# Kernel tuning notes

Measured on AMD Instinct MI355X. Metric: run time of the kernel, lower is better.

Reference implementation:

```python
import math
import jax
import jax.numpy as jnp
from jax import lax

D_MODEL = 1024
BATCH = 2
SEQ = 8192
DEPTH = 2

GRID_W = 64
CTX_LEN = 256

F32 = jnp.float32
NORM_EPS = 1e-6

DN_ALPHA = (2.0 * DEPTH) ** 0.25
DN_BETA = (8.0 * DEPTH) ** -0.25

MLA_HEADS = 8
MLA_NOPE = 64
MLA_ROPE = 32
MLA_V = 64
MLA_Q_LORA = 384
MLA_KV_LORA = 256
MLA_SCALE = (MLA_NOPE + MLA_ROPE) ** -0.5
ROPE_BASE = 10000.0
Q_BLOCK = 128

S5_WIDTH = 512
S5_GROUP = 16
S5_GROUPS = S5_WIDTH // S5_GROUP
S5_STATE = 64
S5_DT_MIN = 1e-3
S5_DT_MAX = 1e-1

EVEN_IN = MLA_Q_LORA + MLA_KV_LORA + MLA_ROPE + S5_WIDTH
EVEN_MIX = MLA_HEADS * MLA_V + S5_WIDTH

HG_HEADS = 8
HG_DK = 128
HG_DV = D_MODEL // HG_HEADS
HG_WIDTH = HG_HEADS * HG_DK
HG_VWIDTH = HG_HEADS * HG_DV
HG_IN = 3 * HG_WIDTH + 2 * HG_VWIDTH
HG_CHUNK = 64

FFN_HIDDEN = 2816
CONV_WIDTH = 3

N_EVEN = (DEPTH + 1) // 2
N_ODD = DEPTH // 2


def _layer_norm(x, g, b):
    xf = x.astype(F32)
    mu = jnp.mean(xf, -1, keepdims=True)
    var = jnp.mean(jnp.square(xf - mu), -1, keepdims=True)
    y = (xf - mu) * lax.rsqrt(var + NORM_EPS)
    return (y * g.astype(F32) + b.astype(F32)).astype(x.dtype)


def _rms_norm(x, g):
    xf = x.astype(F32)
    y = xf * lax.rsqrt(jnp.mean(jnp.square(xf), -1, keepdims=True) + NORM_EPS)
    return (y * g.astype(F32)).astype(x.dtype)


def _axial_rope_tables(length):
    rows = length // GRID_W
    row = jnp.repeat(jnp.arange(rows, dtype=F32), GRID_W)
    col = jnp.tile(jnp.arange(GRID_W, dtype=F32), rows)
    n_freq = MLA_ROPE // 4
    inv = ROPE_BASE ** (-jnp.arange(n_freq, dtype=F32) / n_freq)
    ar = row[:, None] * inv
    ac = col[:, None] * inv
    ang = jnp.concatenate([ar, ar, ac, ac], axis=-1)
    return jnp.cos(ang), jnp.sin(ang)


def _rope(x, cos, sin):
    xs = x.reshape(x.shape[:-1] + (2, 2, MLA_ROPE // 4))
    rot = jnp.stack([-xs[..., 1, :], xs[..., 0, :]], axis=-2).reshape(x.shape)
    return (x * cos + rot * sin).astype(x.dtype)


def _mla_qkv(cq, ckv, kr, q_norm, w_uq, kv_norm, w_ukv, rope):
    b, l = cq.shape[:2]
    q = (_rms_norm(cq, q_norm) @ w_uq).reshape(b, l, MLA_HEADS, MLA_NOPE + MLA_ROPE)
    kv = (_rms_norm(ckv, kv_norm) @ w_ukv).reshape(b, l, MLA_HEADS, MLA_NOPE + MLA_V)
    q_nope, q_rope = q[..., :MLA_NOPE], q[..., MLA_NOPE:]
    k_nope, v = kv[..., :MLA_NOPE], kv[..., MLA_NOPE:]
    if rope is not None:
        cos, sin = rope
        q_rope = _rope(q_rope, cos[:, None], sin[:, None])
        kr = _rope(kr, cos, sin)
    q = jnp.concatenate([q_nope, q_rope], -1)
    k = jnp.concatenate([k_nope, jnp.broadcast_to(kr[:, :, None, :], (b, l, MLA_HEADS, MLA_ROPE))], -1)
    return q, k, v


def _softmax_attend(q, k, v):
    s = jnp.einsum('bqhd,bkhd->bhqk', q, k, preferred_element_type=F32) * MLA_SCALE
    p = jax.nn.softmax(s, axis=-1).astype(v.dtype)
    return jnp.einsum('bhqk,bkhd->bqhd', p, v)


def _blocked_attend(q, k, v):
    b, l, h, d = q.shape
    qb = q.reshape(b, l // Q_BLOCK, Q_BLOCK, h, d).transpose(1, 0, 2, 3, 4)
    ob = lax.map(lambda qq: _softmax_attend(qq, k, v), qb)
    return ob.transpose(1, 0, 2, 3, 4).reshape(b, l, h, v.shape[-1])


def _s5_discretize(lam_re, lam_im, log_dt, b_re, b_im):
    lam_re, lam_im = lam_re.astype(F32), lam_im.astype(F32)
    dt = jnp.exp(log_dt.astype(F32))[:, None]
    mag = jnp.exp(lam_re * dt)
    lb_re = mag * jnp.cos(lam_im * dt)
    lb_im = mag * jnp.sin(lam_im * dt)
    den = lam_re * lam_re + lam_im * lam_im
    nr = lb_re - 1.0
    fr = (nr * lam_re + lb_im * lam_im) / den
    fi = (lb_im * lam_re - nr * lam_im) / den
    b_re, b_im = b_re.astype(F32), b_im.astype(F32)
    bb_re = fr[..., None] * b_re - fi[..., None] * b_im
    bb_im = fr[..., None] * b_im + fi[..., None] * b_re
    return lb_re, lb_im, bb_re, bb_im


def _s5_combine(e1, e2):
    a1r, a1i, b1r, b1i = e1
    a2r, a2i, b2r, b2i = e2
    return (a2r * a1r - a2i * a1i,
            a2r * a1i + a2i * a1r,
            a2r * b1r - a2i * b1i + b2r,
            a2r * b1i + a2i * b1r + b2i)


def _s5_states(u, lb_re, lb_im, bb_re, bb_im, h0):
    x_re = jnp.einsum('blgp,gnp->blgn', u, bb_re)
    x_im = jnp.einsum('blgp,gnp->blgn', u, bb_im)
    if h0 is not None:
        h_re, h_im = h0
        x_re = x_re.at[:, 0].add(lb_re * h_re - lb_im * h_im)
        x_im = x_im.at[:, 0].add(lb_re * h_im + lb_im * h_re)
    a_re = jnp.broadcast_to(lb_re, x_re.shape)
    a_im = jnp.broadcast_to(lb_im, x_im.shape)
    _, _, s_re, s_im = lax.associative_scan(_s5_combine, (a_re, a_im, x_re, x_im), axis=1)
    return s_re, s_im


def _s5_bidirectional(u, disc, c_re, c_im, h0s, need_out):
    y = None
    finals = []
    for d in range(2):
        ud = u if d == 0 else jnp.flip(u, 1)
        s_re, s_im = _s5_states(ud, *disc[d], None if h0s is None else h0s[d])
        finals.append((s_re[:, -1], s_im[:, -1]))
        if need_out:
            yd = (jnp.einsum('blgn,gpn->blgp', s_re, c_re[d].astype(F32))
                  - jnp.einsum('blgn,gpn->blgp', s_im, c_im[d].astype(F32)))
            yd = yd if d == 0 else jnp.flip(yd, 1)
            y = yd if y is None else y + yd
    return y, finals


def _even_mixer(u_ctx, u_lat, w_in, q_norm, w_uq, kv_norm, w_ukv, lam_re, lam_im, log_dt,
                b_re, b_im, c_re, c_im, d_skip, w_glu, w_out, need_ctx):
    cuts = [MLA_Q_LORA, MLA_Q_LORA + MLA_KV_LORA, MLA_Q_LORA + MLA_KV_LORA + MLA_ROPE]
    cq_c, ckv_c, kr_c, s_c = jnp.split(u_ctx @ w_in, cuts, axis=-1)
    cq_l, ckv_l, kr_l, s_l = jnp.split(u_lat @ w_in, cuts, axis=-1)
    b, l = u_lat.shape[:2]
    lc = u_ctx.shape[1]
    rope = _axial_rope_tables(l)
    q_c, k_c, v_c = _mla_qkv(cq_c, ckv_c, kr_c, q_norm, w_uq, kv_norm, w_ukv, None)
    q_l, k_l, v_l = _mla_qkv(cq_l, ckv_l, kr_l, q_norm, w_uq, kv_norm, w_ukv, rope)
    k_all = jnp.concatenate([k_c, k_l], axis=1)
    v_all = jnp.concatenate([v_c, v_l], axis=1)
    att_l = _blocked_attend(q_l, k_all, v_all).reshape(b, l, MLA_HEADS * MLA_V)
    disc = [_s5_discretize(lam_re[d], lam_im[d], log_dt[d], b_re[d], b_im[d]) for d in range(2)]
    us_c = s_c.astype(F32).reshape(b, lc, S5_GROUPS, S5_GROUP)
    us_l = s_l.astype(F32).reshape(b, l, S5_GROUPS, S5_GROUP)
    ys_c, fin_c = _s5_bidirectional(us_c, disc, c_re, c_im, None, need_ctx)
    ys_l, _ = _s5_bidirectional(us_l, disc, c_re, c_im, fin_c, True)
    d_g = d_skip.astype(F32).reshape(S5_GROUPS, S5_GROUP)

    def s5_out(y, us):
        z = (y + d_g * us).reshape(us.shape[0], us.shape[1], S5_WIDTH)
        z = jax.nn.gelu(z).astype(u_lat.dtype)
        return z * jax.nn.sigmoid(z @ w_glu)

    y_lat = jnp.concatenate([att_l, s5_out(ys_l, us_l)], -1) @ w_out
    y_ctx = None
    if need_ctx:
        att_c = _softmax_attend(q_c, k_c, v_c).reshape(b, lc, MLA_HEADS * MLA_V)
        y_ctx = jnp.concatenate([att_c, s5_out(ys_c, us_c)], -1) @ w_out
    return y_ctx, y_lat


def _hgrn_chunk_scan(q, k, v, logf, s0):
    b, l, h, _ = q.shape
    nc = l // HG_CHUNK

    def to_chunks(t):
        return t.reshape(b, nc, HG_CHUNK, h, t.shape[-1]).transpose(1, 0, 3, 2, 4)

    tri = jnp.tril(jnp.ones((HG_CHUNK, HG_CHUNK), dtype=bool))[:, :, None]

    def step(state, xs):
        qc, kc, vc, gc = xs
        cum = jnp.cumsum(gc, axis=-2)
        last = cum[..., -1:, :]
        dec = jnp.exp(jnp.where(tri, cum[..., :, None, :] - cum[..., None, :, :], -jnp.inf))
        scores = jnp.einsum('bhtk,bhsk,bhtsk->bhts', qc, kc, dec)
        o = (jnp.einsum('bhts,bhsv->bhtv', scores, vc)
             + jnp.einsum('bhtk,bhkv->bhtv', qc * jnp.exp(cum), state))
        state = (jnp.exp(last)[..., 0, :, None] * state
                 + jnp.einsum('bhsk,bhsv->bhkv', kc * jnp.exp(last - cum), vc))
        return state, o

    s_fin, o = lax.scan(step, s0, (to_chunks(q), to_chunks(k), to_chunks(v), to_chunks(logf)))
    o = o.transpose(1, 0, 3, 2, 4).reshape(b, l, h, v.shape[-1])
    return o, s_fin


def _hgrn_final_state(k, v, logf):
    tail = jnp.flip(jnp.cumsum(jnp.flip(logf, 1), axis=1), 1) - logf
    return jnp.einsum('blhk,blhv->bhkv', k * jnp.exp(tail), v)


def _odd_mixer(u_ctx, u_lat, w_in, lb, norm_g, w_out, need_ctx):
    cuts = [HG_WIDTH, 2 * HG_WIDTH, 3 * HG_WIDTH, 3 * HG_WIDTH + HG_VWIDTH]

    def prep(u):
        bb, ll = u.shape[:2]
        q, ff, fb, i, g = jnp.split(u @ w_in, cuts, axis=-1)
        heads = lambda t: t.astype(F32).reshape(bb, ll, HG_HEADS, -1)
        dirs = []
        for d, fpre in enumerate((ff, fb)):
            lbd = lb[d].reshape(HG_HEADS, HG_DK)
            f = lbd + (1.0 - lbd) * jax.nn.sigmoid(heads(fpre))
            dirs.append((1.0 - f, jnp.log(f)))
        return heads(q), heads(i), g, dirs

    q_c, v_c, g_c, dirs_c = prep(u_ctx)
    q_l, v_l, g_l, dirs_l = prep(u_lat)
    ident = lambda t: t
    flip = lambda t: jnp.flip(t, 1)
    o_c = None
    o_l = None
    for d in range(2):
        fl = ident if d == 0 else flip
        k_c, lf_c = dirs_c[d]
        k_l, lf_l = dirs_l[d]
        if need_ctx:
            s0 = jnp.zeros((u_ctx.shape[0], HG_HEADS, HG_DK, HG_DV), F32)
            oc, s_c = _hgrn_chunk_scan(fl(q_c), fl(k_c), fl(v_c), fl(lf_c), s0)
# ... rest of the reference not shown
```

## Files before the change

### kernel.hip

```cpp
#include <hip/hip_runtime.h>
#include <cstdio>
#include <cstdint>
#include <cmath>
namespace pg8 {
#define PG8_LAS __attribute__((address_space(3)))
typedef unsigned short bf16_t;
typedef short bf16x8 __attribute__((ext_vector_type(8)));
typedef float f32x4 __attribute__((ext_vector_type(4)));
typedef unsigned u32x4 __attribute__((ext_vector_type(4)));
constexpr int BM = 256, BK = 64, HALF = 128, HTB = HALF * BK * 2  , STAGE_BYTES = 8 * HTB, NXCD = 8, WGM = 8;

__host__ __device__ __forceinline__ int lds_byte(int r, int c) { const int st = (r >> 4) * 2 + (c >> 5), rr = r & 15, cc = c & 31, ob = rr * 64 + cc * 2; return st * 1024 + (ob ^ (((ob >> 9) & 1) << 5)); }
__host__ __device__ __forceinline__ void stage_rc(int b, int& R, int& C) { const int st = b / 1024, sb = b % 1024, swz = sb ^ (((sb >> 9) & 1) << 5); R = (st >> 1) * 16 + swz / 64; C = (st & 1) * 32 + (swz % 64) / 2; }
__host__ __device__ __forceinline__ int perm32(int rho) { const int n = rho >> 4, i = rho & 15; return 8 * (i >> 2) + 4 * n + (i & 3); }

struct Unit { int pm, pn; };
struct Gemm { const bf16_t* A; const bf16_t* Bt; int M, N, K, lda, ldb; };

struct StaticOrder {
    int nM, nN, nwg, G, c;
    __host__ __device__ void init(int M, int N, int G_, int c_) { nM = M / BM; nN = N / BM; nwg = nM * nN; G = G_; c = c_; }
    __host__ __device__ bool next(int i, Unit& u) const {
        const long L = (long)i * G + c; if (L >= nwg) return false;
        int wgid = (int)L; { const int q = nwg / NXCD, r = nwg % NXCD, xcd = wgid % NXCD, off = wgid / NXCD; wgid = (xcd < r ? xcd * (q + 1) : r * (q + 1) + (xcd - r) * q) + off; }
// ... 297 lines not shown
        } else {
            XB_SPIN(xb_ld(&bar[XB_XGEN(b.x)]) == gen, bar);
            __builtin_amdgcn_fence(__ATOMIC_ACQUIRE, "agent");
            asm volatile("s_waitcnt vmcnt(0)" ::: "memory");
        }
    }
    __syncthreads();
}


struct Frame {
    LAS unsigned char* lds;
    int tid, lane, wave, vcu, G;
};
constexpr int PTR_OFF = LDSCTL_OFF + 1024;
__device__ __forceinline__ const float* inp(const Frame& F, int i) {
    const LAS unsigned* p = (const LAS unsigned*)(F.lds + PTR_OFF) + 2 * i;
    const unsigned lo = __builtin_amdgcn_readfirstlane(p[0]), hi = __builtin_amdgcn_readfirstlane(p[1]);
    return (const float*)(const GAS float*)(((unsigned long long)hi << 32) | lo);
}
__device__ __forceinline__ unsigned char* ws_(const Frame& F) { return (unsigned char*)inp(F, 31); }
__device__ __forceinline__ float* out_(const Frame& F) { return (float*)inp(F, 32); }
__device__ __forceinline__ int modrow_of(int m) { return m < TL ? (m >> 13) : 2; }
__device__ __forceinline__ const float* xin_row(const Frame& F, int m) { return m < TL ? inp(F, 0) + (size_t)m * D : inp(F, 2) + (size_t)(m - TL) * D; }
__device__ __forceinline__ float* xres_row(const Frame& F, int m) { return m < TL ? out_(F) + (size_t)m * D : (float*)(ws_(F) + WS_XC) + (size_t)(m - TL) * D; }
__device__ __forceinline__ const float* modvec(const Frame& F, int layer, int mr, int part) { return (const float*)(ws_(F) + WS_MOD) + (size_t)(layer * 3 + mr) * 6144 + part * 1024; }

__device__ __forceinline__ void tr_item(const float* W, int ldw, int k0, int n0, bf16* dst, int dpitch, LAS float* scr, int lane) {
    { f32x4 v[8];
#pragma unroll
      for (int i = 0; i < 8; ++i) v[i] = *(const GAS f32x4*)(W + (size_t)(k0 + 8 * i + (lane >> 3)) * ldw + n0 + 4 * (lane & 7));
#pragma unroll
      for (int i = 0; i < 8; ++i) { LAS float* d = scr + (8 * i + (lane >> 3)) * 33 + 4 * (lane & 7); d[0] = v[i].x; d[1] = v[i].y; d[2] = v[i].z; d[3] = v[i].w; } }
    LDS_WAIT(); asm volatile("" ::: "memory");
    const int c = lane & 7;
#pragma unroll
    for (int j = 0; j < 4; ++j) { const int n = (lane >> 3) + 8 * j; const LAS float* s = scr + (8 * c) * 33 + n;
        v4u o; o.x = pk2(s[0 * 33], s[1 * 33]); o.y = pk2(s[2 * 33], s[3 * 33]); o.z = pk2(s[4 * 33], s[5 * 33]); o.w = pk2(s[6 * 33], s[7 * 33]);
        *(GAS v4u*)(dst + (size_t)n * dpitch + 8 * c) = o; }
    LDS_WAIT(); asm volatile("" ::: "memory");
}
__device__ __forceinline__ bool tr_plain(int& r, const float* W, int K, int N, bf16* WT, LAS float* scr, int lane) {
    const int nblk = N / 32, cnt = (K / 64) * nblk;
    if (r >= cnt) { r -= cnt; return false; }
    const int kb = r / nblk, nb = r % nblk;
    tr_item(W, N, 64 * kb, 32 * nb, WT + (size_t)(32 * nb) * K + 64 * kb, K, scr, lane); return true;
}
__device__ __forceinline__ bool tr_ffn1(int& r, const float* W, bf16* WT, LAS float* scr, int lane) {
    const int nblk = 5632 / 32, cnt = 16 * nblk;
    if (r >= cnt) { r -= cnt; return false; }
    const int kb = r / nblk, nb = r % nblk, n0 = 32 * nb, half = n0 / FFH, j = n0 % FFH, drow = (j >> 7) * 256 + half * 128 + (j & 127);
    tr_item(W, 5632, 64 * kb, n0, WT + (size_t)drow * 1024 + 64 * kb, 1024, scr, lane); return true;
}
__device__ __forceinline__ void p0_prologue(Frame& F) {
    {
        LAS float* sv = (LAS float*)(F.lds + RING_OFF);
        LAS float* red = sv + 3072;
        for (int i = F.tid; i < 3072; i += 512) { const int r = i >> 10, k = i & 1023; const float cv = (r < 2) ? inp(F, 1)[r * 1024 + k] : inp(F, 3)[k]; sv[i] = cv / (1.0f + __expf(-cv)); }
        __syncthreads();
        for (int it = blockIdx.x; it < 192; it += F.G) {
            const int layer = it / 96, cg = it % 96, col = cg * 64 + F.lane, k0 = F.wave * 128;
            const float* w = inp(F, 4) + ((size_t)layer * 1024 + k0) * 6144 + col;
            float a0 = 0.f, a1 = 0.f, a2 = 0.f;
#pragma unroll 16
            for (int k = 0; k < 128; ++k) { const float wv = w[(size_t)k * 6144]; a0 += sv[k0 + k] * wv; a1 += sv[1024 + k0 + k] * wv; a2 += sv[2048 + k0 + k] * wv; }
            red[(F.wave * 3 + 0) * 64 + F.lane] = a0; red[(F.wave * 3 + 1) * 64 + F.lane] = a1; red[(F.wave * 3 + 2) * 64 + F.lane] = a2;
            __syncthreads();
            if (F.tid < 192) { const int r = F.tid >> 6, l = F.tid & 63; float s = inp(F, 5)[layer * 6144 + cg * 64 + l];
#pragma unroll
                for (int wv = 0; wv < 8; ++wv) s += red[(wv * 3 + r) * 64 + l];
                ((float*)(ws_(F) + WS_MOD))[(size_t)(layer * 3 + r) * 6144 + cg * 64 + l] = s; }
            __syncthreads();
        }
        __syncthreads();
    }
    {
        const int gt = F.vcu * 512 + F.tid, NT = F.G * 512;
        for (int i = gt; i < 2048; i += NT) { const int dir = i >> 10, c = i & 1023; const float l0 = inp(F, 28)[(0 * 2 + dir) * 1024 + c], l1 = inp(F, 28)[(1 * 2 + dir) * 1024 + c];
            ((float*)(ws_(F) + WS_LBV))[i] = 1.0f / (1.0f + expf(l0 - l1)); }
        for (int i = gt; i < 1024; i += NT) { const int pos = i >> 3, f = i & 7; const float inv = powf(10000.0f, -(float)f / 8.0f); const float ang = (float)pos * inv;
            ((float*)(ws_(F) + WS_ROPE))[2 * i] = cosf(ang); ((float*)(ws_(F) + WS_ROPE))[2 * i + 1] = sinf(ang); }
        for (int i = gt; i < 2 * FFH; i += NT) { const int layer = i / FFH, j = i % FFH; const float* cwp = inp(F, 9) + (size_t)layer * 3 * FFH + j;
            v2u w; w.x = pk2(cwp[0], cwp[FFH]); w.y = pk2(cwp[2 * FFH], inp(F, 10)[(size_t)layer * FFH + j]); *(GAS v2u*)((bf16*)(ws_(F) + WS_CWT) + (size_t)i * 4) = w; }
        for (int i = gt; i < 96 * 1024 / 8; i += NT) ((GAS v4u*)(ws_(F) + WS_WIN0 + (size_t)1184 * 1024 * 2))[i] = (v4u){0u, 0u, 0u, 0u};
    }
    {
        LAS float* scr = (LAS float*)(F.lds + RING_OFF + F.wave * 16384);
        const int gw = F.vcu * NWAVES + F.wave, NGW = F.G * NWAVES;
        constexpr int NITEMS = 592 + 144 + 128 + 128 + 512 + 2 * 2816 + 2 * 1408 + 2560 + 512;
        for (int it = gw; it < NITEMS; it += NGW) {
            int r = it;
            if (tr_plain(r, inp(F, 12), 1024, 1184, (bf16*)(ws_(F) + WS_WIN0), scr, F.lane)) continue;
            if (tr_plain(r, inp(F, 14), 384, 768, (bf16*)(ws_(F) + WS_WUQ), scr, F.lane)) continue;
            if (tr_plain(r, inp(F, 16), 256, 1024, (bf16*)(ws_(F) + WS_WUKV), scr, F.lane)) continue;
            if (tr_plain(r, inp(F, 25), 512, 512, (bf16*)(ws_(F) + WS_WGLU), scr, F.lane)) continue;
            if (tr_plain(r, inp(F, 26), 1024, 1024, (bf16*)(ws_(F) + WS_WOUT0), scr, F.lane)) continue;
            if (tr_ffn1(r, inp(F, 8), (bf16*)(ws_(F) + WS_F1T0), scr, F.lane)) continue;
            if (tr_ffn1(r, inp(F, 8) + (size_t)1024 * 5632, (bf16*)(ws_(F) + WS_F1T1), scr, F.lane)) continue;
            if (tr_plain(r, inp(F, 11), 2816, 1024, (bf16*)(ws_(F) + WS_F2T0), scr, F.lane)) continue;
            if (tr_plain(r, inp(F, 11) + (size_t)2816 * 1024, 2816, 1024, (bf16*)(ws_(F) + WS_F2T1), scr, F.lane)) continue;
            if (tr_plain(r, inp(F, 27), 1024, 5120, (bf16*)(ws_(F) + WS_HGINT), scr, F.lane)) continue;
            tr_plain(r, inp(F, 30), 1024, 1024, (bf16*)(ws_(F) + WS_HGOUTT), scr, F.lane);
        }
    }
}

__device__ __forceinline__ void store_mod_bf16(const Frame& F, const f32x4 (&v)[4], int m, int layer, int part_sh) {
    const int mr = modrow_of(m);
    const GAS f32x4* sh = (const GAS f32x4*)modvec(F, layer, mr, part_sh) + F.lane;
    const GAS f32x4* sc = (const GAS f32x4*)modvec(F, layer, mr, part_sh + 1) + F.lane;
    GAS v2u* o = (GAS v2u*)((bf16*)(ws_(F) + WS_A) + (size_t)m * D) + F.lane;
#pragma unroll
    for (int j = 0; j < 4; ++j) { const f32x4 s = sc[64 * j], h = sh[64 * j]; const f32x4 y = v[j] * (s + 1.0f) + h; v2u w; w.x = pk2(y.x, y.y); w.y = pk2(y.z, y.w); o[64 * j] = w; }
}
__device__ __forceinline__ void ph_init_rows(Frame& F) {
    const int gw = F.vcu * NWAVES + F.wave, NGW = F.G * NWAVES;
    for (int m = gw; m < TT; m += NGW) {
        const GAS f32x4* xr = (const GAS f32x4*)xin_row(F, m) + F.lane; GAS f32x4* xo = (GAS f32x4*)xres_row(F, m) + F.lane;
        f32x4 v[4];
#pragma unroll
        for (int j = 0; j < 4; ++j) { v[j] = xr[64 * j]; xo[64 * j] = (m >= TL) ? v[j] * DN_ALPHA : v[j]; }
        store_mod_bf16(F, v, m, 0, 0);
    }
}
__device__ __forceinline__ void ph_layernorm(Frame& F, int nrows, int layer, int which, int next_layer, int next_part_sh, const float* slabs = nullptr, int nslabs = 0) {
    const int gw = F.vcu * NWAVES + F.wave, NGW = F.G * NWAVES;
    const GAS f32x4* gg = (const GAS f32x4*)(inp(F, 6) + (size_t)(layer * 2 + which) * D) + F.lane;
    const GAS f32x4* bb = (const GAS f32x4*)(inp(F, 7) + (size_t)(layer * 2 + which) * D) + F.lane;
    for (int m0 = gw; m0 < nrows; m0 += 2 * NGW) {
        const int m1 = m0 + NGW; const bool has1 = m1 < nrows; const int m1c = has1 ? m1 : m0;
        GAS f32x4* xr0 = (GAS f32x4*)xres_row(F, m0) + F.lane; GAS f32x4* xr1 = (GAS f32x4*)xres_row(F, m1c) + F.lane;
        f32x4 v[4], w[4]; float s0 = 0.f, s1 = 0.f;
#pragma unroll
        for (int j = 0; j < 4; ++j) { v[j] = xr0[64 * j]; w[j] = xr1[64 * j]; }
        if (nslabs > 0 && m1c >= TL) {
            for (int sl = 0; sl < nslabs; ++sl) { const GAS f32x4* p1 = (const GAS f32x4*)(slabs + ((size_t)sl * TC + (m1c - TL)) * D) + F.lane;
#pragma unroll
                for (int j = 0; j < 4; ++j) w[j] += p1[64 * j];
                if (m0 >= TL) { const GAS f32x4* p0 = (const GAS f32x4*)(slabs + ((size_t)sl * TC + (m0 - TL)) * D) + F.lane;
#pragma unroll
                    for (int j = 0; j < 4; ++j) v[j] += p0[64 * j]; } }
        }
// ... 59 lines not shown
        const bool isctx = m >= TL; const int t = isctx ? ((m - TL) & 255) : (m & 8191), len = isctx ? CTXL : SEQ;
        const bool hp = t > 0, hn = t < len - 1;
        const bf16* ac_ = AB + (size_t)(g64 * 4 + (which ? 3 : 0)) * FFH;
        const bf16* ap_ = which ? AB + (size_t)(g64 * 4 + 2) * FFH : AB + (size_t)((g64 - 1) * 4 + 3) * FFH;
        const bf16* an_ = which ? AB + (size_t)((g64 + 1) * 4 + 0) * FFH : AB + (size_t)(g64 * 4 + 1) * FFH;
        const bf16* gt_ = GB + (size_t)(g64 * 2 + which) * FFH;
#pragma unroll
        for (int ci = 0; ci < 6; ++ci) { const int ch = F.lane + 64 * ci; if (ch >= FFH / 8) break;
            const int j0 = 8 * ch; float ac[8], ap[8], an[8], gt[8], o[8];
            unpack8(*(const GAS v4u*)(ac_ + j0), ac); unpack8(*(const GAS v4u*)(gt_ + j0), gt);
            if (hp) unpack8(*(const GAS v4u*)(ap_ + j0), ap); else {
#pragma unroll
                for (int j = 0; j < 8; ++j) ap[j] = 0.f; }
            if (hn) unpack8(*(const GAS v4u*)(an_ + j0), an); else {
#pragma unroll
                for (int j = 0; j < 8; ++j) an[j] = 0.f; }
#pragma unroll
            for (int j = 0; j < 8; ++j) { const float cv = cb[j0 + j] + cw[j0 + j] * ap[j] + cw[FFH + j0 + j] * ac[j] + cw[2 * FFH + j0 + j] * an[j]; o[j] = siluf_(cv) * gt[j]; }
            *(GAS v4u*)(HG + (size_t)m * FFH + j0) = pack8(o);
        }
    }
}
__device__ __forceinline__ void ph_hg_gate(Frame& F) {
    const int gw = F.vcu * NWAVES + F.wave, NGW = F.G * NWAVES;
    bf16* O = (bf16*)(ws_(F) + WS_O); const bf16* G = (const bf16*)(ws_(F) + WS_G);
    const int c0 = 16 * F.lane; float ng[16];
#pragma unroll
    for (int j = 0; j < 16; ++j) ng[j] = inp(F, 29)[(c0 + j) & 127];
    for (int m = gw; m < TL; m += NGW) {
        float o[16], g[16]; unpack8(*(const GAS v4u*)(O + (size_t)m * D + c0), o); unpack8(*(const GAS v4u*)(O + (size_t)m * D + c0 + 8), o + 8);
        unpack8(*(const GAS v4u*)(G + (size_t)m * D + c0), g); unpack8(*(const GAS v4u*)(G + (size_t)m * D + c0 + 8), g + 8);
        float ss = 0.f;
#pragma unroll
        for (int j = 0; j < 16; ++j) ss += o[j] * o[j];
        ss += __shfl_xor(ss, 1); ss += __shfl_xor(ss, 2); ss += __shfl_xor(ss, 4);
        const float sc = 1.f / sqrtf(ss * (1.f / 128.f) + NORM_EPS);
#pragma unroll
        for (int j = 0; j < 16; ++j) o[j] = o[j] * sc * ng[j] * siluf_(g[j]);
        *(GAS v4u*)(O + (size_t)m * D + c0) = pack8(o); *(GAS v4u*)(O + (size_t)m * D + c0 + 8) = pack8(o + 8);
    }
}

typedef short bf16x8_t __attribute__((ext_vector_type(8)));
typedef float f32x16 __attribute__((ext_vector_type(16)));
__device__ __forceinline__ int crow(int r, int hi) { return (r & 3) + 8 * (r >> 2) + 4 * hi; }
constexpr int NCH = TT / 64;
__device__ __forceinline__ void p0_s5_tables(Frame& F) {
    LAS unsigned char* L = F.lds + RING_OFF;
    LAS double* lam = (LAS double*)L;
    LAS float* bb = (LAS float*)(L + 1024);
    LAS float* cc = (LAS float*)(L + 1024 + 8192);
    LAS float* pw = (LAS float*)(L + 1024 + 16384);
    unsigned char* ws = ws_(F);
    for (int item = (int)blockIdx.x - 192; item >= 0 && item < 64; item += F.G) {
        const int g = item >> 1, d = item & 1;
        __syncthreads();
        if (F.tid < 64) { const int n = F.tid, pi = (d * 32 + g) * 64 + n;
            const double lre = inp(F, 17)[pi], lim = inp(F, 18)[pi], dt = exp((double)inp(F, 19)[d * 32 + g]);
            const double mag = exp(lre * dt), are = mag * cos(lim * dt), aim = mag * sin(lim * dt), den = lre * lre + lim * lim, nr = are - 1.0;
            const double fr = (nr * lre + aim * lim) / den, fi = (aim * lre - nr * lim) / den;
            lam[2 * n] = lre * dt; lam[2 * n + 1] = lim * dt;
            for (int q = 0; q < 16; ++q) { const double br = inp(F, 20)[(size_t)pi * 16 + q], bi = inp(F, 21)[(size_t)pi * 16 + q];
                bb[(n * 16 + q) * 2] = (float)(fr * br - fi * bi); bb[(n * 16 + q) * 2 + 1] = (float)(fr * bi + fi * br); } }
        for (int i = F.tid; i < 1024; i += 512) { const int p = i >> 6, n = i & 63; cc[i * 2] = inp(F, 22)[((size_t)(d * 32 + g) * 16 + p) * 64 + n]; cc[i * 2 + 1] = inp(F, 23)[((size_t)(d * 32 + g) * 16 + p) * 64 + n]; }
        __syncthreads();
        if (F.tid < 64) { const int n = F.tid; const double m1 = exp(lam[2 * n]), ar = m1 * cos(lam[2 * n + 1]), ai = m1 * sin(lam[2 * n + 1]);
            double pr = 1.0, pim = 0.0;
            for (int e = 0; e <= 64; ++e) { pw[(e * 64 + n) * 2] = (float)pr; pw[(e * 64 + n) * 2 + 1] = (float)pim; const double nr = pr * ar - pim * ai, ni = pr * ai + pim * ar; pr = nr; pim = ni; } }
        __syncthreads();
        { bf16* WF = (bf16*)(ws + WS_WF) + (size_t)g * 256 * 1024;
          for (int i = F.tid; i < 128 * 128; i += 512) { const int row = i >> 7, grp = i & 127, c = row >> 6, n = row & 63, sI = grp >> 1, q0 = (grp & 1) * 8, e = d ? sI : 63 - sI;
              const float pr = pw[(e * 64 + n) * 2], pim = pw[(e * 64 + n) * 2 + 1]; float o[8];
#pragma unroll
              for (int j = 0; j < 8; ++j) { const float br = bb[(n * 16 + q0 + j) * 2], bi = bb[(n * 16 + q0 + j) * 2 + 1]; o[j] = c ? (pr * bi + pim * br) : (pr * br - pim * bi); }
              *(GAS v4u*)(WF + (size_t)(d * 128 + row) * 1024 + sI * 16 + q0) = pack8(o); } }
        { bf16* WC = (bf16*)(ws + WS_WC) + (size_t)g * 1024 * 256;
          for (int i = F.tid; i < 1024 * 16; i += 512) { const int row = i >> 4, grp = i & 15, t = row >> 4, p = row & 15, c = grp >> 3, n0 = (grp & 7) * 8, ex = d ? 64 - t : t + 1; float o[8];
#pragma unroll
              for (int j = 0; j < 8; ++j) { const int n = n0 + j; const float pr = pw[(ex * 64 + n) * 2], pim = pw[(ex * 64 + n) * 2 + 1], cr = cc[(p * 64 + n) * 2], ci = cc[(p * 64 + n) * 2 + 1];
                  o[j] = c ? -(cr * pim + ci * pr) : (cr * pr - ci * pim); }
              *(GAS v4u*)(WC + (size_t)row * 256 + d * 128 + c * 64 + n0) = pack8(o); } }
        { bf16* TP = (bf16*)(ws + WS_TOEP) + (size_t)g * 127 * 256; float* T0 = (float*)(ws + WS_T0) + (size_t)(g * 2 + d) * 256;
          for (int i = F.tid; i < 64 * 16; i += 512) { const int tau = i >> 4, p = i & 15; float acc[16];
#pragma unroll
              for (int q = 0; q < 16; ++q) acc[q] = 0.f;
              for (int n = 0; n < 64; ++n) { const float pr = pw[(tau * 64 + n) * 2], pim = pw[(tau * 64 + n) * 2 + 1], cr = cc[(p * 64 + n) * 2], ci = cc[(p * 64 + n) * 2 + 1];
                  const float tr = cr * pr - ci * pim, ti = cr * pim + ci * pr;
                  const LAS f32x4* bq = (const LAS f32x4*)(bb + n * 32);
#pragma unroll
                  for (int q4 = 0; q4 < 8; ++q4) { const f32x4 v = bq[q4]; acc[2 * q4] += tr * v.x - ti * v.y; acc[2 * q4 + 1] += tr * v.z - ti * v.w; } }
              if (tau == 0) {
#pragma unroll
                  for (int q = 0; q < 16; ++q) T0[p * 16 + q] = acc[q]; }
              else { bf16* o = TP + (size_t)(d ? 63 - tau : 63 + tau) * 256 + p * 16; *(GAS v4u*)o = pack8(acc); *(GAS v4u*)(o + 8) = pack8(acc + 8); } } }
        if (F.tid < 64) { float* A64 = (float*)(ws + WS_A64) + (size_t)((g * 2 + d) * 64 + F.tid) * 2; A64[0] = pw[(64 * 64 + F.tid) * 2]; A64[1] = pw[(64 * 64 + F.tid) * 2 + 1]; }
    }
    __syncthreads();
}
__device__ __forceinline__ void ph_s5_finals(Frame& F) {
    const int lane = F.lane, r32 = lane & 31, hh = lane >> 5, wave = F.wave;
    unsigned char* ws = ws_(F);
    for (int u = blockIdx.x; u < 288; u += F.G) {
        const int g = u / 9, nb = u % 9; int chunk = nb * 32 + r32; const bool valid = chunk < NCH; if (!valid) chunk = NCH - 1;
        const bf16* ub = (const bf16*)(ws + WS_UG) + ((size_t)g * TT + (size_t)chunk * 64) * 16 + 8 * hh;
        const bf16* wf = (const bf16*)(ws + WS_WF) + ((size_t)(g * 256 + 32 * wave + r32)) * 1024 + 8 * hh;
        f32x16 acc;
#pragma unroll
        for (int r = 0; r < 16; ++r) acc[r] = 0.f;
#pragma unroll 16
        for (int sI = 0; sI < 64; ++sI) { const bf16x8_t a = *(const GAS bf16x8_t*)(wf + 16 * sI), b = *(const GAS bf16x8_t*)(ub + 16 * sI); acc = __builtin_amdgcn_mfma_f32_32x32x16_bf16(a, b, acc, 0, 0, 0); }
        if (valid) { float* fo = (float*)(ws + WS_FIN) + ((size_t)g * NCH + chunk) * 256 + 32 * wave + 4 * hh;
#pragma unroll
            for (int k = 0; k < 4; ++k) *(GAS f32x4*)(fo + 8 * k) = (f32x4){acc[4 * k], acc[4 * k + 1], acc[4 * k + 2], acc[4 * k + 3]}; }
    }
}
__device__ __forceinline__ int s5_chunk_of(int step, int d, int b) { return step < 4 ? 256 + 4 * b + (d ? 3 - step : step) : 128 * b + (d ? 127 - (step - 4) : step - 4); }
__device__ __forceinline__ void ph_s5_carry(Frame& F) {
    if (F.wave >= 3) return;
    unsigned char* ws = ws_(F);
    for (int item = ((int)F.G - 1 - (int)blockIdx.x) * 3 + F.wave; item < 128; item += 3 * F.G) {
        const int g = item >> 2, d = (item >> 1) & 1, b = item & 1, n = F.lane;
        const float a_r = ((const float*)(ws + WS_A64))[((g * 2 + d) * 64 + n) * 2], a_i = ((const float*)(ws + WS_A64))[((g * 2 + d) * 64 + n) * 2 + 1];
        const float* Fb = (const float*)(ws + WS_FIN) + (size_t)g * NCH * 256 + d * 128 + n; bf16* Sb = (bf16*)(ws + WS_SIN) + (size_t)g * NCH * 256 + d * 128 + n;
        float sr = 0.f, si = 0.f;
        for (int s0 = 0; s0 < 132; s0 += 12) {
            float fr[12], fi[12];
#pragma unroll
            for (int j = 0; j < 12; ++j) { const int c = s5_chunk_of(s0 + j, d, b); fr[j] = Fb[(size_t)c * 256]; fi[j] = Fb[(size_t)c * 256 + 64]; }
#pragma unroll
            for (int j = 0; j < 12; ++j) { const int c = s5_chunk_of(s0 + j, d, b); Sb[(size_t)c * 256] = (bf16)f2bf(sr); Sb[(size_t)c * 256 + 64] = (bf16)f2bf(si);
                const float nr = a_r * sr - a_i * si + fr[j], ni = a_r * si + a_i * sr + fi[j]; sr = nr; si = ni; }
        }
    }
}
constexpr int TP_PITCH = 48;
__device__ __forceinline__ void ph_s5_out(Frame& F) {
    LAS unsigned char* L = F.lds + RING_OFF;
    const int lane = F.lane, r32 = lane & 31, hh = lane >> 5, wave = F.wave, tid = F.tid;
    unsigned char* ws = ws_(F);
    for (int u = blockIdx.x; u < 288; u += F.G) {
        const int g = u / 9, nb = u % 9; int chunk = nb * 32 + r32; const bool valid = chunk < NCH; if (!valid) chunk = NCH - 1;
        __syncthreads();
        { const GAS v4u* tp = (const GAS v4u*)((const bf16*)(ws + WS_TOEP) + (size_t)g * 127 * 256); const float* t0 = (const float*)(ws + WS_T0) + (size_t)g * 512;
          for (int c = tid; c < 127 * 32; c += 512) { const int di = c >> 5, p = (c >> 1) & 15, half = c & 1; v4u v;
              if (di == 63) { float o[8];
#pragma unroll
                  for (int j = 0; j < 8; ++j) o[j] = t0[p * 16 + half * 8 + j] + t0[256 + p * 16 + half * 8 + j];
                  v = pack8(o); }
// ... 456 lines not shown
                    if (r64 <= 1 || r64 >= 62) { const int slot = r64 <= 1 ? r64 : r64 - 60; const f32x4 ra = acc[ai][0][m][n];
                        v2u w; w.x = pk2(ra[0], ra[1]); w.y = pk2(ra[2], ra[3]); *(GAS v2u*)(ab + (size_t)(g64 * 4 + slot) * FFH + hc) = w;
                        if (r64 == 0 || r64 == 63) { const f32x4 rg = acc[ai][1][m][n]; v2u wg; wg.x = pk2(rg[0], rg[1]); wg.y = pk2(rg[2], rg[3]); *(GAS v2u*)(gb + (size_t)(g64 * 2 + (r64 == 63 ? 1 : 0)) * FFH + hc) = wg; } }
                }
                __builtin_amdgcn_sched_barrier(0);
            }
        }
    }
};
template <class E> __device__ __forceinline__ void run_gemm_off(Frame& F, const bf16* A, int lda, const bf16* Bt, int ldb, int M, int N, int K, const E& e, int boff) {
    pg8::Gemm g{A, Bt, M, N, K, lda, ldb}; pg8::StaticOrder S; S.init(M, N, F.G, (int)((blockIdx.x + F.G - boff) % F.G));
    pg8::gemm_phase<E, pg8::StaticOrder, true, true>(F.lds + RING_OFF, g, S, e);
}
template <class E> __device__ __forceinline__ void run_gemm(Frame& F, const bf16* A, int lda, const bf16* Bt, int ldb, int M, int N, int K, const E& e) {
    pg8::Gemm g{A, Bt, M, N, K, lda, ldb}; pg8::StaticOrder S; S.init(M, N, F.G, (int)blockIdx.x);
    pg8::gemm_phase<E, pg8::StaticOrder, true, true>(F.lds + RING_OFF, g, S, e);
}

constexpr int NPH = 26;
struct Args { const float* in[31]; float* out; unsigned char* ws; int ph_lo, ph_hi; };
__global__ void __launch_bounds__(NWAVES * 64, 2) mk_fwd(Args args) {
    extern __shared__ __attribute__((aligned(16))) unsigned char lds[];
    Frame F;
    F.lds = (LAS unsigned char*)lds;
    F.tid = threadIdx.x; F.lane = F.tid & 63; F.wave = __builtin_amdgcn_readfirstlane(F.tid >> 6);
    F.G = gridDim.x; { const int bx = blockIdx.x; F.vcu = (F.G % 8 == 0) ? (bx % 8) * (F.G / 8) + bx / 8 : bx; }
    for (int u = F.tid; u < (LDS_BYTES - LDSCTL_OFF) / 4; u += NWAVES * 64) ((LAS unsigned*)(F.lds + LDSCTL_OFF))[u] = 0u;
    __syncthreads();
    if (F.tid == 0) {
#pragma unroll
        for (int i = 0; i < 31; ++i) ((LAS unsigned long long*)(F.lds + PTR_OFF))[i] = (unsigned long long)args.in[i];
        ((LAS unsigned long long*)(F.lds + PTR_OFF))[31] = (unsigned long long)args.ws; ((LAS unsigned long long*)(F.lds + PTR_OFF))[32] = (unsigned long long)args.out;
    }
    __syncthreads();
    const int lo = args.ph_lo, hi = args.ph_hi;
    const bool multi = (hi - lo) > 1;
    if (multi) (void)xcd_barrier_post((unsigned*)ws_(F) + CW_BAR, (volatile LAS unsigned*)(F.lds + MISC_OFF) + 8);
#ifndef ONLY_PHASE
#define ONLY_PHASE -1
#endif
#define WSP ws_(F)
#define MODP ((const float*)(ws_(F) + WS_MOD))
#define ABUF ((bf16*)(ws_(F) + WS_A))
#ifndef SKIP_PHASE
#define SKIP_PHASE -1
#endif
#define IN(k) ((ONLY_PHASE < 0 || ONLY_PHASE == (k)) && SKIP_PHASE != (k) && lo <= (k) && (k) < hi)
#define SEAM(k) do { if (IN(k) && IN((k) + 1)) { XcdBarrier bar_; bar_.bar = (unsigned*)ws_(F) + CW_BAR; bar_.x = xb_xcc_id(); bar_.st = (volatile LAS unsigned*)(F.lds + MISC_OFF) + 8; xcd_barrier(bar_); } asm volatile("" : "+v"(F.tid), "+v"(F.lane)); } while (0)
    int pk = 0;
#ifndef REPEAT_PHASE
#define REPEAT_PHASE -1
#endif
#define PHASE(...) do { if (IN(pk)) { __VA_ARGS__ } if (REPEAT_PHASE == pk && IN(pk)) { { XcdBarrier bar_; bar_.bar = (unsigned*)ws_(F) + CW_BAR; bar_.x = xb_xcc_id(); bar_.st = (volatile LAS unsigned*)(F.lds + MISC_OFF) + 8; xcd_barrier(bar_); } asm volatile("" : "+v"(F.tid), "+v"(F.lane)); { __VA_ARGS__ } } SEAM(pk); ++pk; } while (0)
    PHASE( p0_prologue(F); p0_s5_tables(F); );
    PHASE( ph_init_rows(F); );
    PHASE( pg8::Epi8<FInProj> e{{(bf16*)(WSP + WS_CQKV), (bf16*)(WSP + WS_UG)}}; run_gemm(F, ABUF, D, (const bf16*)(WSP + WS_WIN0), D, TT, EVEN_IN_PAD, D, e); );
    PHASE( ph_s5_finals(F); );
    PHASE( ph_s5_carry(F); );
    PHASE( ph_mla_norm(F); );
    PHASE(
#ifndef DUPQ
#define DUPQ 1
#endif
#ifndef DUPKV
#define DUPKV 1
#endif
        _Pragma("unroll") for (int rep = 0; rep < DUPQ; ++rep) { pg8::Epi8<FQ> e{{(bf16*)(WSP + WS_QB), (const float*)(WSP + WS_ROPE)}}; run_gemm(F, (const bf16*)(WSP + WS_CQKV), CQKV_LD, (const bf16*)(WSP + WS_WUQ), 384, TT, 768, 384, e); }
        _Pragma("unroll") for (int rep = 0; rep < DUPKV; ++rep) { pg8::Epi8<FKV> e{{(bf16*)(WSP + WS_KB), (bf16*)(WSP + WS_VB)}}; run_gemm(F, (const bf16*)(WSP + WS_CQKV) + 384, CQKV_LD, (const bf16*)(WSP + WS_WUKV), 256, TT, 1024, 256, e); }
    );
    PHASE( ph_s5_out(F); );
    PHASE( ph_attn(F); );
    PHASE( EpiGlu e{(const bf16*)(WSP + WS_Z), (bf16*)(WSP + WS_MIX)}; run_gemm(F, (const bf16*)(WSP + WS_Z), 512, (const bf16*)(WSP + WS_WGLU), 512, TT, 512, 512, e); );
    PHASE( EpiResid e{out_(F), (float*)(WSP + WS_XC), MODP + 0 * 3 * 6144 + 2 * 1024, 1, 0}; run_gemm(F, (const bf16*)(WSP + WS_MIX), D, (const bf16*)(WSP + WS_WOUT0), D, TT, D, D, e); );
    PHASE( ph_layernorm(F, TT, 0, 0, 0, 3, nullptr, 0); );
    PHASE( EpiConvGate e{(bf16*)(WSP + WS_HG), (bf16*)(WSP + WS_AB), (bf16*)(WSP + WS_GB), (const bf16*)(WSP + WS_CWT)}; run_gemm(F, ABUF, D, (const bf16*)(WSP + WS_F1T0), D, TT, 2 * FFH, D, e); );
    PHASE( ph_convfix(F, TT, 0); );
    PHASE( EpiResid e{out_(F), (float*)(WSP + WS_XC), MODP + 0 * 3 * 6144 + 5 * 1024, 1, 0}; run_gemm(F, (const bf16*)(WSP + WS_HG), FFH, (const bf16*)(WSP + WS_F2T0), FFH, TT, D, FFH, e); );
    PHASE( ph_layernorm(F, TT, 0, 1, 1, 0, nullptr, 0); );
    PHASE( pg8::Epi8<FHgIn> e{{(bf16*)(WSP + WS_QFFI), (bf16*)(WSP + WS_G)}}; run_gemm(F, ABUF, D, (const bf16*)(WSP + WS_HGINT), D, TT, 5120, D, e); );
    PHASE( ph_hgrn_states(F); );
    PHASE( ph_hgrn_out(F); );
    PHASE( ph_hg_gate(F); );
    PHASE( EpiResid e{out_(F), (float*)(WSP + WS_XC), MODP + 1 * 3 * 6144 + 2 * 1024, 1, 0}; run_gemm(F, (const bf16*)(WSP + WS_O), D, (const bf16*)(WSP + WS_HGOUTT), D, TL, D, D, e); );
    PHASE( ph_layernorm(F, TL, 1, 0, 1, 3); );
    PHASE( EpiConvGate e{(bf16*)(WSP + WS_HG), (bf16*)(WSP + WS_AB), (bf16*)(WSP + WS_GB), (const bf16*)(WSP + WS_CWT) + (size_t)FFH * 4}; run_gemm(F, ABUF, D, (const bf16*)(WSP + WS_F1T1), D, TL, 2 * FFH, D, e); );
    PHASE( ph_convfix(F, TL, 1); );
    PHASE( EpiResid e{out_(F), (float*)(WSP + WS_XC), MODP + 1 * 3 * 6144 + 5 * 1024, 1, 0}; run_gemm(F, (const bf16*)(WSP + WS_HG), FFH, (const bf16*)(WSP + WS_F2T1), FFH, TL, D, FFH, e); );
    PHASE( ph_layernorm(F, TL, 1, 1, -1, 0); );
#undef PHASE
#undef IN
#undef SEAM
}

extern "C" void kernel_launch(void* const* d_in, const int* in_sizes, int n_in, void* d_out, int out_size, void* d_ws, size_t ws_size, hipStream_t stream) {
    static int grid = 0;
    if (grid == 0) {
        if (n_in != 31 || out_size != TL * D || ws_size < WS_END) { fprintf(stderr, "kernel_launch: unexpected shapes n_in %d out %d ws %zu\n", n_in, out_size, ws_size); grid = -1; return; }
        int dev = 0, cus = 0;
        if (hipGetDevice(&dev) != hipSuccess || hipDeviceGetAttribute(&cus, hipDeviceAttributeMultiprocessorCount, dev) != hipSuccess) { grid = -1; return; }
        if (hipFuncSetAttribute((const void*)mk_fwd, hipFuncAttributeMaxDynamicSharedMemorySize, LDS_BYTES) != hipSuccess) { fprintf(stderr, "kernel_launch: hipFuncSetAttribute failed\n"); grid = -1; return; }
        int per_cu = 0;
        if (hipOccupancyMaxActiveBlocksPerMultiprocessor(&per_cu, (const void*)mk_fwd, NWAVES * 64, LDS_BYTES) != hipSuccess || per_cu < 1) fprintf(stderr, "kernel_launch: occupancy query says %d\n", per_cu);
        (void)hipGetLastError();
        grid = cus;
    }
    if (grid < 0) return;
    if (hipMemsetAsync((char*)d_ws + WS_CTL, 0, CTL_ZERO_BYTES, stream) != hipSuccess) return;
// ... 10 lines not shown
```

Measured before the change: 2.287 ms.

## Split S5 table build across four parts per item and vectorise LDS reads

```diff
diff --git a/kernel.hip b/kernel.hip
--- a/kernel.hip
+++ b/kernel.hip
@@ -373,12 +373,22 @@
     const int kb = r / nblk, nb = r % nblk, n0 = 32 * nb, half = n0 / FFH, j = n0 % FFH, drow = (j >> 7) * 256 + half * 128 + (j & 127);
     tr_item(W, 5632, 64 * kb, n0, WT + (size_t)drow * 1024 + 64 * kb, 1024, scr, lane); return true;
 }
+#ifndef DUP_GEMV
+#define DUP_GEMV 1
+#endif
+#ifndef DUP_TR
+#define DUP_TR 1
+#endif
+#ifndef DUP_S5T
+#define DUP_S5T 1
+#endif
 __device__ __forceinline__ void p0_prologue(Frame& F) {
     {
         LAS float* sv = (LAS float*)(F.lds + RING_OFF);
         LAS float* red = sv + 3072;
         for (int i = F.tid; i < 3072; i += 512) { const int r = i >> 10, k = i & 1023; const float cv = (r < 2) ? inp(F, 1)[r * 1024 + k] : inp(F, 3)[k]; sv[i] = cv / (1.0f + __expf(-cv)); }
         __syncthreads();
+        for (int rep_ = 0; rep_ < DUP_GEMV; ++rep_)
         for (int it = blockIdx.x; it < 192; it += F.G) {
             const int layer = it / 96, cg = it % 96, col = cg * 64 + F.lane, k0 = F.wave * 128;
             const float* w = inp(F, 4) + ((size_t)layer * 1024 + k0) * 6144 + col;
@@ -409,6 +419,7 @@
         LAS float* scr = (LAS float*)(F.lds + RING_OFF + F.wave * 16384);
         const int gw = F.vcu * NWAVES + F.wave, NGW = F.G * NWAVES;
         constexpr int NITEMS = 592 + 144 + 128 + 128 + 512 + 2 * 2816 + 2 * 1408 + 2560 + 512;
+        for (int rep_ = 0; rep_ < DUP_TR; ++rep_)
         for (int it = gw; it < NITEMS; it += NGW) {
             int r = it;
             if (tr_plain(r, inp(F, 12), 1024, 1184, (bf16*)(ws_(F) + WS_WIN0), scr, F.lane)) continue;
@@ -574,36 +585,36 @@
     LAS float* cc = (LAS float*)(L + 1024 + 8192);
     LAS float* pw = (LAS float*)(L + 1024 + 16384);
     unsigned char* ws = ws_(F);
-    for (int item = (int)blockIdx.x - 192; item >= 0 && item < 64; item += F.G) {
+    for (int item4 = blockIdx.x; item4 < 256; item4 += F.G) {
+        const int item = item4 >> 2, part = item4 & 3;
         const int g = item >> 1, d = item & 1;
         __syncthreads();
         if (F.tid < 64) { const int n = F.tid, pi = (d * 32 + g) * 64 + n;
             const double lre = inp(F, 17)[pi], lim = inp(F, 18)[pi], dt = exp((double)inp(F, 19)[d * 32 + g]);
             const double mag = exp(lre * dt), are = mag * cos(lim * dt), aim = mag * sin(lim * dt), den = lre * lre + lim * lim, nr = are - 1.0;
             const double fr = (nr * lre + aim * lim) / den, fi = (aim * lre - nr * lim) / den;
-            lam[2 * n] = lre * dt; lam[2 * n + 1] = lim * dt;
             for (int q = 0; q < 16; ++q) { const double br = inp(F, 20)[(size_t)pi * 16 + q], bi = inp(F, 21)[(size_t)pi * 16 + q];
-                bb[(n * 16 + q) * 2] = (float)(fr * br - fi * bi); bb[(n * 16 + q) * 2 + 1] = (float)(fr * bi + fi * br); } }
+                bb[(n * 16 + q) * 2] = (float)(fr * br - fi * bi); bb[(n * 16 + q) * 2 + 1] = (float)(fr * bi + fi * br); }
+            double pr = 1.0, pim = 0.0;
+            for (int e = 0; e <= 64; ++e) { pw[(e * 64 + n) * 2] = (float)pr; pw[(e * 64 + n) * 2 + 1] = (float)pim; const double n_r = pr * are - pim * aim, n_i = pr * aim + pim * are; pr = n_r; pim = n_i; } }
         for (int i = F.tid; i < 1024; i += 512) { const int p = i >> 6, n = i & 63; cc[i * 2] = inp(F, 22)[((size_t)(d * 32 + g) * 16 + p) * 64 + n]; cc[i * 2 + 1] = inp(F, 23)[((size_t)(d * 32 + g) * 16 + p) * 64 + n]; }
         __syncthreads();
-        if (F.tid < 64) { const int n = F.tid; const double m1 = exp(lam[2 * n]), ar = m1 * cos(lam[2 * n + 1]), ai = m1 * sin(lam[2 * n + 1]);
-            double pr = 1.0, pim = 0.0;
-            for (int e = 0; e <= 64; ++e) { pw[(e * 64 + n) * 2] = (float)pr; pw[(e * 64 + n) * 2 + 1] = (float)pim; const double nr = pr * ar - pim * ai, ni = pr * ai + pim * ar; pr = nr; pim = ni; } }
-        __syncthreads();
         { bf16* WF = (bf16*)(ws + WS_WF) + (size_t)g * 256 * 1024;
-          for (int i = F.tid; i < 128 * 128; i += 512) { const int row = i >> 7, grp = i & 127, c = row >> 6, n = row & 63, sI = grp >> 1, q0 = (grp & 1) * 8, e = d ? sI : 63 - sI;
+          for (int i = part * 4096 + F.tid; i < (part + 1) * 4096; i += 512) { const int row = i >> 7, grp = i & 127, c = row >> 6, n = row & 63, sI = grp >> 1, q0 = (grp & 1) * 8, e = d ? sI : 63 - sI;
               const float pr = pw[(e * 64 + n) * 2], pim = pw[(e * 64 + n) * 2 + 1]; float o[8];
-#pragma unroll
-              for (int j = 0; j < 8; ++j) { const float br = bb[(n * 16 + q0 + j) * 2], bi = bb[(n * 16 + q0 + j) * 2 + 1]; o[j] = c ? (pr * bi + pim * br) : (pr * br - pim * bi); }
+              const LAS f32x4* bq = (const LAS f32x4*)(bb + (n * 16 + q0) * 2);
+#pragma unroll
+              for (int j4 = 0; j4 < 4; ++j4) { const f32x4 v = bq[j4]; o[2 * j4] = c ? (pr * v.y + pim * v.x) : (pr * v.x - pim * v.y); o[2 * j4 + 1] = c ? (pr * v.w + pim * v.z) : (pr * v.z - pim * v.w); }
               *(GAS v4u*)(WF + (size_t)(d * 128 + row) * 1024 + sI * 16 + q0) = pack8(o); } }
         { bf16* WC = (bf16*)(ws + WS_WC) + (size_t)g * 1024 * 256;
-          for (int i = F.tid; i < 1024 * 16; i += 512) { const int row = i >> 4, grp = i & 15, t = row >> 4, p = row & 15, c = grp >> 3, n0 = (grp & 7) * 8, ex = d ? 64 - t : t + 1; float o[8];
-#pragma unroll
-              for (int j = 0; j < 8; ++j) { const int n = n0 + j; const float pr = pw[(ex * 64 + n) * 2], pim = pw[(ex * 64 + n) * 2 + 1], cr = cc[(p * 64 + n) * 2], ci = cc[(p * 64 + n) * 2 + 1];
-                  o[j] = c ? -(cr * pim + ci * pr) : (cr * pr - ci * pim); }
+          for (int i = part * 4096 + F.tid; i < (part + 1) * 4096; i += 512) { const int row = i >> 4, grp = i & 15, t = row >> 4, p = row & 15, c = grp >> 3, n0 = (grp & 7) * 8, ex = d ? 64 - t : t + 1; float o[8];
+              const LAS f32x4* pq = (const LAS f32x4*)(pw + (ex * 64 + n0) * 2); const LAS f32x4* cq = (const LAS f32x4*)(cc + (p * 64 + n0) * 2);
+#pragma unroll
+              for (int j4 = 0; j4 < 4; ++j4) { const f32x4 pv = pq[j4], cv = cq[j4];
+                  o[2 * j4] = c ? -(cv.x * pv.y + cv.y * pv.x) : (cv.x * pv.x - cv.y * pv.y); o[2 * j4 + 1] = c ? -(cv.z * pv.w + cv.w * pv.z) : (cv.z * pv.z - cv.w * pv.w); }
               *(GAS v4u*)(WC + (size_t)row * 256 + d * 128 + c * 64 + n0) = pack8(o); } }
         { bf16* TP = (bf16*)(ws + WS_TOEP) + (size_t)g * 127 * 256; float* T0 = (float*)(ws + WS_T0) + (size_t)(g * 2 + d) * 256;
-          for (int i = F.tid; i < 64 * 16; i += 512) { const int tau = i >> 4, p = i & 15; float acc[16];
+          for (int i = part * 256 + F.tid; i < (part + 1) * 256; i += 512) { const int tau = i >> 4, p = i & 15; float acc[16];
 #pragma unroll
               for (int q = 0; q < 16; ++q) acc[q] = 0.f;
               for (int n = 0; n < 64; ++n) { const float pr = pw[(tau * 64 + n) * 2], pim = pw[(tau * 64 + n) * 2 + 1], cr = cc[(p * 64 + n) * 2], ci = cc[(p * 64 + n) * 2 + 1];
@@ -615,7 +626,7 @@
 #pragma unroll
                   for (int q = 0; q < 16; ++q) T0[p * 16 + q] = acc[q]; }
               else { bf16* o = TP + (size_t)(d ? 63 - tau : 63 + tau) * 256 + p * 16; *(GAS v4u*)o = pack8(acc); *(GAS v4u*)(o + 8) = pack8(acc + 8); } } }
-        if (F.tid < 64) { float* A64 = (float*)(ws + WS_A64) + (size_t)((g * 2 + d) * 64 + F.tid) * 2; A64[0] = pw[(64 * 64 + F.tid) * 2]; A64[1] = pw[(64 * 64 + F.tid) * 2 + 1]; }
+        if (part == 0 && F.tid < 64) { float* A64 = (float*)(ws + WS_A64) + (size_t)((g * 2 + d) * 64 + F.tid) * 2; A64[0] = pw[(64 * 64 + F.tid) * 2]; A64[1] = pw[(64 * 64 + F.tid) * 2 + 1]; }
     }
     __syncthreads();
 }
@@ -1178,7 +1189,7 @@
 #define REPEAT_PHASE -1
 #endif
 #define PHASE(...) do { if (IN(pk)) { __VA_ARGS__ } if (REPEAT_PHASE == pk && IN(pk)) { { XcdBarrier bar_; bar_.bar = (unsigned*)ws_(F) + CW_BAR; bar_.x = xb_xcc_id(); bar_.st = (volatile LAS unsigned*)(F.lds + MISC_OFF) + 8; xcd_barrier(bar_); } asm volatile("" : "+v"(F.tid), "+v"(F.lane)); { __VA_ARGS__ } } SEAM(pk); ++pk; } while (0)
-    PHASE( p0_prologue(F); p0_s5_tables(F); );
+    PHASE( p0_prologue(F); for (int rep_ = 0; rep_ < DUP_S5T; ++rep_) p0_s5_tables(F); );
     PHASE( ph_init_rows(F); );
     PHASE( pg8::Epi8<FInProj> e{{(bf16*)(WSP + WS_CQKV), (bf16*)(WSP + WS_UG)}}; run_gemm(F, ABUF, D, (const bf16*)(WSP + WS_WIN0), D, TT, EVEN_IN_PAD, D, e); );
     PHASE( ph_s5_finals(F); );
```

New measurement: 2.252 ms. Within noise of the previous version (-1.5%).
